# Performance work log

Measured on AMD Instinct MI355X. Metric: run time of the kernel, lower is better.

The kernel has to match this reference:

```python
"""Hybrid decoder layer with parallel head groups (Hymba-style integration).

Per layer (pre-RMSNorm residual sub-layers):
  1. token mixing: one combined input projection of RMSNorm(x) whose columns are
     partitioned between two head groups that read the same normalised input:
       - forgetting attention (FoX): 8 heads x 64, QK-norm, data-dependent
         forget-gate cumulative-sum logit bias, causal, swept in 128-query blocks
       - S5 diagonal state space: 512 channels in 32 groups of 16, each group
         driving one 64-dim complex-diagonal state (MIMO), ZOH discretisation,
         lax.associative_scan over positions, y = Re(C x) + D u, GELU then GLU
     each group output is RMS-normalised, concatenated, one output projection.
  2. cross-attention (4 heads x 256, QK-norm) into 256 memory tokens mem.
  3. gated MLP with a causal depthwise width-3 convolution on the gate branch
     before SiLU (ConvFFN / MixFFN style).
Inputs: x (BATCH, SEQ, D_MODEL), mem (BATCH, 256, D_MODEL), per-layer params
stacked on a leading DEPTH axis. Output: (BATCH, SEQ, D_MODEL).
"""
import math
import jax, jax.numpy as jnp
from jax import lax

D_MODEL = 1024
BATCH = 16
SEQ = 2048
DEPTH = 1

N_MEM = 256
FOX_WIDTH = D_MODEL // 2
HEAD_DIM = 64
N_FOX_HEADS = FOX_WIDTH // HEAD_DIM
Q_BLOCK = 128
S5_WIDTH = D_MODEL - FOX_WIDTH
S5_GROUP_CH = 16
S5_GROUPS = S5_WIDTH // S5_GROUP_CH
S5_STATE = 64
N_X_HEADS = 4
X_HEAD_DIM = D_MODEL // N_X_HEADS
D_FF = 128 * ((8 * D_MODEL // 3 + 127) // 128)
CONV_W = 3
IN_COLS = 3 * FOX_WIDTH + N_FOX_HEADS + S5_WIDTH
EPS = 1e-6


def _rms_norm(x, g):
    xf = x.astype(jnp.float32)
    y = xf * lax.rsqrt(jnp.mean(xf * xf, axis=-1, keepdims=True) + EPS)
    return (y * g.astype(jnp.float32)).astype(x.dtype)


def _fox_attention(q, k, v, log_f):
    """q, k, v: (B, H, L, Dh); log_f: (B, H, L) float32 log forget gates."""
    L = q.shape[2]
    c = jnp.cumsum(log_f, axis=-1)
    scale = HEAD_DIM ** -0.5
    outs = []
    for blk in range(L // Q_BLOCK):
        qs = blk * Q_BLOCK
        ke = qs + Q_BLOCK
        s = jnp.einsum('bhqd,bhkd->bhqk', q[:, :, qs:ke], k[:, :, :ke]).astype(jnp.float32) * scale
        s = s + c[:, :, qs:ke, None] - c[:, :, None, :ke]
        mask = jnp.arange(ke)[None, :] <= (qs + jnp.arange(Q_BLOCK))[:, None]
        s = jnp.where(mask, s, -jnp.inf)
        p = jax.nn.softmax(s, axis=-1).astype(v.dtype)
        outs.append(jnp.einsum('bhqk,bhkd->bhqd', p, v[:, :, :ke]))
    return jnp.concatenate(outs, axis=2)


def _cdiag_combine(left, right):
    """Associative combine for x_t = a_t * x_{t-1} + b_t with complex a, b as (re, im)."""
    a1r, a1i, b1r, b1i = left
    a2r, a2i, b2r, b2i = right
    ar = a2r * a1r - a2i * a1i
    ai = a2r * a1i + a2i * a1r
    br = a2r * b1r - a2i * b1i + b2r
    bi = a2r * b1i + a2i * b1r + b2i
    return (ar, ai, br, bi)


def _s5(u, a_re, a_im, log_dt, b_re, b_im, c_re, c_im, d):
    """u: (B, L, S5_WIDTH). Returns Re(C x_t) + D u_t, shape (B, L, S5_WIDTH), float32."""
    Bsz, L, _ = u.shape
    uf = u.astype(jnp.float32).reshape(Bsz, L, S5_GROUPS, S5_GROUP_CH)
    ar = a_re.astype(jnp.float32)
    ai = a_im.astype(jnp.float32)
    dt = jnp.exp(log_dt.astype(jnp.float32))[:, None]
    mag = jnp.exp(ar * dt)
    lb_r = mag * jnp.cos(ai * dt)
    lb_i = mag * jnp.sin(ai * dt)
    den = ar * ar + ai * ai
    nr = lb_r - 1.0
    coef_r = (nr * ar + lb_i * ai) / den
    coef_i = (lb_i * ar - nr * ai) / den
    br = b_re.astype(jnp.float32)
    bi = b_im.astype(jnp.float32)
    bb_r = coef_r[:, :, None] * br - coef_i[:, :, None] * bi
    bb_i = coef_r[:, :, None] * bi + coef_i[:, :, None] * br
    bu_r = jnp.einsum('blgc,gpc->lbgp', uf, bb_r)
    bu_i = jnp.einsum('blgc,gpc->lbgp', uf, bb_i)
    a_r = jnp.broadcast_to(lb_r[None, None], (L, 1, S5_GROUPS, S5_STATE))
    a_i = jnp.broadcast_to(lb_i[None, None], (L, 1, S5_GROUPS, S5_STATE))
    _, _, xr, xi = lax.associative_scan(_cdiag_combine, (a_r, a_i, bu_r, bu_i), axis=0)
    y = (jnp.einsum('lbgp,gcp->blgc', xr, c_re.astype(jnp.float32))
         - jnp.einsum('lbgp,gcp->blgc', xi, c_im.astype(jnp.float32))
         + d.astype(jnp.float32) * uf)
    return y.reshape(Bsz, L, S5_WIDTH)


def _causal_dwconv(a, w, b):
    """a: (B, L, C); w: (CONV_W, C), last tap multiplies the current position; b: (C,)."""
    L = a.shape[1]
    ap = jnp.pad(a, ((0, 0), (CONV_W - 1, 0), (0, 0)))
    out = b
    for i in range(CONV_W):
        out = out + w[i] * ap[:, i:i + L]
    return out


def setup_inputs(seed: int = 0) -> dict:
    key = jax.random.key(seed)
    ks = jax.random.split(key, 40)
    f32 = jnp.float32

    def nrm(k, shape, scale):
        return jax.random.normal(k, shape, f32) * scale

    def gain(k, shape):
        return 1.0 + 0.02 * jax.random.normal(k, shape, f32)

    Ld = DEPTH
    n_idx = jnp.arange(S5_STATE, dtype=f32)
    inp = {
        "x": jax.random.normal(ks[0], (BATCH, SEQ, D_MODEL), f32),
        "mem": jax.random.normal(ks[1], (BATCH, N_MEM, D_MODEL), f32),
        "norm_mix": gain(ks[2], (Ld, D_MODEL)),
        "w_in": nrm(ks[3], (Ld, D_MODEL, IN_COLS), D_MODEL ** -0.5),
        "fox_q_norm": gain(ks[4], (Ld, HEAD_DIM)),
        "fox_k_norm": gain(ks[5], (Ld, HEAD_DIM)),
        "fox_f_bias": 3.0 + 0.5 * jax.random.normal(ks[6], (Ld, N_FOX_HEADS), f32),
        "s5_a_re": -0.5 + 0.01 * jax.random.normal(ks[7], (Ld, S5_GROUPS, S5_STATE), f32),
        "s5_a_im": math.pi * n_idx[None, None, :] + 0.01 * jax.random.normal(ks[8], (Ld, S5_GROUPS, S5_STATE), f32),
        "s5_log_dt": jax.random.uniform(ks[9], (Ld, S5_GROUPS), f32, math.log(1e-3), math.log(1e-1)),
        "s5_b_re": nrm(ks[10], (Ld, S5_GROUPS, S5_STATE, S5_GROUP_CH), (2 * S5_GROUP_CH) ** -0.5),
        "s5_b_im": nrm(ks[11], (Ld, S5_GROUPS, S5_STATE, S5_GROUP_CH), (2 * S5_GROUP_CH) ** -0.5),
        "s5_c_re": nrm(ks[12], (Ld, S5_GROUPS, S5_GROUP_CH, S5_STATE), (2 * S5_STATE) ** -0.5),
        "s5_c_im": nrm(ks[13], (Ld, S5_GROUPS, S5_GROUP_CH, S5_STATE), (2 * S5_STATE) ** -0.5),
        "s5_d": nrm(ks[14], (Ld, S5_GROUPS, S5_GROUP_CH), 1.0),
        "s5_w_glu": nrm(ks[15], (Ld, S5_WIDTH, S5_WIDTH), S5_WIDTH ** -0.5),
        "s5_b_glu": nrm(ks[16], (Ld, S5_WIDTH), 0.02),
        "out_norm_fox": gain(ks[17], (Ld, FOX_WIDTH)),
        "out_norm_s5": gain(ks[18], (Ld, S5_WIDTH)),
        "w_out": nrm(ks[19], (Ld, D_MODEL, D_MODEL), D_MODEL ** -0.5),
        "norm_cross": gain(ks[20], (Ld, D_MODEL)),
        "norm_mem": gain(ks[21], (Ld, D_MODEL)),
        "w_xq": nrm(ks[22], (Ld, D_MODEL, D_MODEL), D_MODEL ** -0.5),
        "w_xkv": nrm(ks[23], (Ld, D_MODEL, 2 * D_MODEL), D_MODEL ** -0.5),
        "xq_norm": gain(ks[24], (Ld, X_HEAD_DIM)),
        "xk_norm": gain(ks[25], (Ld, X_HEAD_DIM)),
        "w_xo": nrm(ks[26], (Ld, D_MODEL, D_MODEL), D_MODEL ** -0.5),
        "norm_ffn": gain(ks[27], (Ld, D_MODEL)),
        "w_ffn_up": nrm(ks[28], (Ld, D_MODEL, 2 * D_FF), D_MODEL ** -0.5),
        "ffn_conv_w": nrm(ks[29], (Ld, CONV_W, D_FF), CONV_W ** -0.5),
        "ffn_conv_b": nrm(ks[30], (Ld, D_FF), 0.02),
        "w_ffn_down": nrm(ks[31], (Ld, D_FF, D_MODEL), D_FF ** -0.5),
    }
    return inp


def reference(x, mem, norm_mix, w_in, fox_q_norm, fox_k_norm, fox_f_bias,
              s5_a_re, s5_a_im, s5_log_dt, s5_b_re, s5_b_im, s5_c_re, s5_c_im,
              s5_d, s5_w_glu, s5_b_glu, out_norm_fox, out_norm_s5, w_out,
              norm_cross, norm_mem, w_xq, w_xkv, xq_norm, xk_norm, w_xo,
              norm_ffn, w_ffn_up, ffn_conv_w, ffn_conv_b, w_ffn_down):
    Bsz, L, _ = x.shape
    h = x
    for l in range(DEPTH):
        hn = _rms_norm(h, norm_mix[l])
        proj = hn @ w_in[l]
        q, k, v, f_logit, u = jnp.split(
            proj, [FOX_WIDTH, 2 * FOX_WIDTH, 3 * FOX_WIDTH, 3 * FOX_WIDTH + N_FOX_HEADS], axis=-1)
        q = _rms_norm(q.reshape(Bsz, L, N_FOX_HEADS, HEAD_DIM), fox_q_norm[l]).transpose(0, 2, 1, 3)
        k = _rms_norm(k.reshape(Bsz, L, N_FOX_HEADS, HEAD_DIM), fox_k_norm[l]).transpose(0, 2, 1, 3)
        v = v.reshape(Bsz, L, N_FOX_HEADS, HEAD_DIM).transpose(0, 2, 1, 3)
        log_f = jax.nn.log_sigmoid(f_logit.astype(jnp.float32) + fox_f_bias[l].astype(jnp.float32))
        fox = _fox_attention(q, k, v, log_f.transpose(0, 2, 1))
        fox = fox.transpose(0, 2, 1, 3).reshape(Bsz, L, FOX_WIDTH)

        y = _s5(u, s5_a_re[l], s5_a_im[l], s5_log_dt[l], s5_b_re[l], s5_b_im[l],
                s5_c_re[l], s5_c_im[l], s5_d[l])
        y = jax.nn.gelu(y)
        y = y * jax.nn.sigmoid(y @ s5_w_glu[l].astype(jnp.float32) + s5_b_glu[l].astype(jnp.float32))
        y = y.astype(h.dtype)

        mixed = jnp.concatenate([_rms_norm(fox, out_norm_fox[l]), _rms_norm(y, out_norm_s5[l])], axis=-1)
        h = h + mixed @ w_out[l]

        hn = _rms_norm(h, norm_cross[l])
        mn = _rms_norm(mem, norm_mem[l])
        xq = _rms_norm((hn @ w_xq[l]).reshape(Bsz, L, N_X_HEADS, X_HEAD_DIM), xq_norm[l])
        xk, xv = jnp.split(mn @ w_xkv[l], 2, axis=-1)
        xk = _rms_norm(xk.reshape(Bsz, N_MEM, N_X_HEADS, X_HEAD_DIM), xk_norm[l])
        xv = xv.reshape(Bsz, N_MEM, N_X_HEADS, X_HEAD_DIM)
        s = jnp.einsum('bqhd,bmhd->bhqm', xq, xk).astype(jnp.float32) * (X_HEAD_DIM ** -0.5)
        p = jax.nn.softmax(s, axis=-1).astype(xv.dtype)
        xo = jnp.einsum('bhqm,bmhd->bqhd', p, xv).reshape(Bsz, L, D_MODEL)
        h = h + xo @ w_xo[l]

        hn = _rms_norm(h, norm_ffn[l])
        gate, up = jnp.split(hn @ w_ffn_up[l], 2, axis=-1)
        gate = _causal_dwconv(gate, ffn_conv_w[l], ffn_conv_b[l])
        h = h + (jax.nn.silu(gate) * up) @ w_ffn_down[l]
    return h
```

## Files before the change

### kernel.hip

```cpp
#include <hip/hip_runtime.h>
#include <hip/hip_bf16.h>
#include <cstdio>
#include <cstdint>
#include <cmath>

constexpr int BATCH = 16, SEQ = 2048, DM = 1024, T = BATCH * SEQ;
constexpr int NMEM = 256, TM = BATCH * NMEM;
constexpr int FOXW = 512, HD = 64, NFH = 8;
constexpr int S5W = 512, S5G = 32, S5C = 16, S5P = 64;
constexpr int NXH = 4, XHD = 256;
constexpr int DFF = 2816;
constexpr int INCOLS = 2056;
constexpr float EPS = 1e-6f;
constexpr int TC = 32, NCH = SEQ / TC;
constexpr int UGP = TC * 16 + 128;
constexpr float LOG2E = 1.4426950408889634f;
constexpr float C2Q = 0.125f * LOG2E;

#define LAS __attribute__((address_space(3)))
typedef unsigned short bf16_t;
typedef short bf16x8 __attribute__((ext_vector_type(8)));
typedef float f32x4 __attribute__((ext_vector_type(4)));
typedef float f32x2 __attribute__((ext_vector_type(2)));
typedef unsigned u32x4 __attribute__((ext_vector_type(4)));
// ... 2 lines not shown
__device__ __forceinline__ unsigned f2bf(float f) { unsigned u = __builtin_bit_cast(unsigned, f); return (u + 0x7fffu + ((u >> 16) & 1u)) >> 16; }
typedef __bf16 bf16x2_hw __attribute__((ext_vector_type(2)));
__device__ __forceinline__ unsigned pk2(float lo, float hi) { f32x2 v = {lo, hi}; bf16x2_hw b = __builtin_convertvector(v, bf16x2_hw); return __builtin_bit_cast(unsigned, b); }
__device__ __forceinline__ float bflo(unsigned w) { return __builtin_bit_cast(float, w << 16); }
__device__ __forceinline__ float bfhi(unsigned w) { return __builtin_bit_cast(float, w & 0xffff0000u); }
__device__ __forceinline__ float wave_sum(float v) {
#pragma unroll
    for (int o = 1; o < 64; o <<= 1) v += __shfl_xor(v, o);
    return v;
}

__device__ __forceinline__ float red_fq(float v) {
    v += __builtin_bit_cast(float, __builtin_amdgcn_ds_swizzle(__builtin_bit_cast(int, v), 0x401F));
    float a = v, b = v;
    asm volatile("s_nop 1\n\tv_permlane32_swap_b32 %0, %1\n\ts_nop 1" : "+v"(a), "+v"(b));
    return a + b;
}

constexpr size_t MiB = 1u << 20;
constexpr size_t WS_WIN = 1 * MiB, WS_WGLU = 5 * MiB, WS_WOUT = 6 * MiB, WS_WXQ = 8 * MiB, WS_WXK = 10 * MiB, WS_WXV = 12 * MiB, WS_WXO = 14 * MiB,
                 WS_WUP = 16 * MiB, WS_WDN = 27 * MiB, WS_BTY = 33 * MiB, WS_BTE = 53 * MiB, WS_KTAB = 61 * MiB, WS_LB32 = 62 * MiB, WS_LOGF = 63 * MiB,
                 WS_CB = 64 * MiB, WS_SSQF = 65 * MiB, WS_SSQY = 66 * MiB, WS_SSQ1 = 67 * MiB, WS_SSQ2 = 69 * MiB, WS_SSQQ = 71 * MiB, WS_PSUM = 73 * MiB,
                 WS_SSQK = 75 * MiB, WS_SCK = 76 * MiB, WS_RS2 = 77 * MiB;
constexpr size_t WS_HN = 80 * MiB, WS_FOX = 80 * MiB, WS_Y1 = 112 * MiB, WS_QST = 80 * MiB, WS_H2B = 80 * MiB;
constexpr size_t WS_MN = 144 * MiB, WS_KST = 152 * MiB, WS_VT = 160 * MiB;
constexpr size_t WS_Q = 168 * MiB, WS_K = 200 * MiB, WS_V = 232 * MiB, WS_Y2 = 168 * MiB, WS_MIXN = 200 * MiB, WS_P = 168 * MiB;
constexpr size_t WS_UG = 264 * MiB, WS_EPART = 304 * MiB, WS_H1B = 264 * MiB, WS_XO = 336 * MiB;
constexpr size_t WS_G = 144 * MiB, WS_U = 320 * MiB, WS_END = 496 * MiB;

namespace pg8 {
constexpr int BM = 256, BK = 64, HALF = 128, HTB = HALF * BK * 2, STAGE_BYTES = 8 * HTB;
__device__ __forceinline__ int lds_byte(int r, int c) { const int st = (r >> 4) * 2 + (c >> 5), rr = r & 15, cc = c & 31, ob = rr * 64 + cc * 2; return st * 1024 + (ob ^ (((ob >> 9) & 1) << 5)); }
__device__ __forceinline__ void stage_rc(int b, int& R, int& C) { const int st = b / 1024, sb = b % 1024, swz = sb ^ (((sb >> 9) & 1) << 5); R = (st >> 1) * 16 + swz / 64; C = (st & 1) * 32 + (swz % 64) / 2; }
__device__ __forceinline__ int perm32(int rho) { const int n = rho >> 4, i = rho & 15; return 8 * (i >> 2) + 4 * n + (i & 3); }

struct Unit { int pm, pn; long offA, offB; };
struct Gemm { const bf16_t* A; const bf16_t* Bt; int lda, ldb, K; };

template <class Epi, class Sched>
__device__ __forceinline__ void gemm_phase(LAS unsigned char* lds, const Gemm g, const Sched& S, const Epi& E) {
    int tid = threadIdx.x; asm volatile("" : "+v"(tid));
    const int wid = __builtin_amdgcn_readfirstlane(tid >> 6), lane = tid & 63, wr = wid >> 2, wc = wid & 3, fr = lane & 15, fq = lane >> 4;
    const int K = g.K, nt = K / BK;
    unsigned voffA[2], voffB[2];
#pragma unroll
    for (int i = 0; i < 2; ++i) { int R, C; stage_rc(tid * 16 + i * 8192, R, C); const int Rb = (R & ~31) + perm32(R & 31);
        voffA[i] = (unsigned)(R * g.lda + C) * 2u; voffB[i] = (unsigned)(Rb * g.ldb + C) * 2u; }
    const size_t kstep = (size_t)(BK * 2);
    const size_t hstepA = (size_t)HALF * g.lda * 2, hstepB = (size_t)HALF * g.ldb * 2;
// ... 13 lines not shown
#define PG8_SCHED __builtin_amdgcn_sched_barrier(0)
    Unit cur, nxt; int ui = 0;
    if (!S.next(0, cur)) return;
    f32x4 acc[2][2][4][2];
#pragma unroll
    for (int a = 0; a < 2; ++a)
#pragma unroll
        for (int b = 0; b < 2; ++b)
#pragma unroll
            for (int m = 0; m < 4; ++m)
#pragma unroll
                for (int n = 0; n < 2; ++n) acc[a][b][m][n] = (f32x4){0.f, 0.f, 0.f, 0.f};
    bf16x8 At[4][2], B0[2][2], B1[2][2];
    const char* cA = (const char*)g.A + cur.offA; const char* cB = (const char*)g.Bt + cur.offB;
    PG8_STAGE(PG8_SB(0, 0), cB, voffB); PG8_STAGE(PG8_SB(0, 1), cB + hstepB, voffB); PG8_STAGE(PG8_SA(0, 0), cA, voffA); PG8_STAGE(PG8_SA(0, 1), cA + hstepA, voffA);
    if (wr == 1) PG8_BAR;
    PG8_WAIT_V(2); PG8_BAR;
    PG8_STAGE(PG8_SB(1, 0), cB + kstep, voffB); PG8_STAGE(PG8_SA(1, 0), cA + kstep, voffA); PG8_STAGE(PG8_SB(1, 1), cB + hstepB + kstep, voffB);
    PG8_WAIT_V(6); PG8_BAR;
    for (;;) {
        const bool has_next = S.next(ui + 1, nxt);
        const char* nA = has_next ? (const char*)g.A + nxt.offA : cA; const char* nB = has_next ? (const char*)g.Bt + nxt.offB : cB;
        for (int t = 0; t < nt; t += 2) {
            const bool last = (t == nt - 2);
            const char* a1 = cA + (size_t)(t + 1) * kstep;
            const char* a2 = last ? nA : cA + (size_t)(t + 2) * kstep; const char* b2 = last ? nB : cB + (size_t)(t + 2) * kstep;
            const char* a3 = a2 + kstep; const char* b3 = b2 + kstep;
            PG8_LDB(B0, 0, 0); PG8_LDB(B1, 0, 1); PG8_SCHED; PG8_LDA(At, 0, 0); PG8_STAGE(PG8_SA(1, 1), a1 + hstepA, voffA);
            PG8_WAIT_V(8); PG8_WAIT_L(0); PG8_BAR; PG8_MMA(0, 0, At, B0); PG8_MMA(0, 1, At, B1); PG8_BAR; PG8_SCHED;
            PG8_LDA(At, 0, 1); PG8_STAGE(PG8_SB(0, 0), b2, voffB); PG8_STAGE(PG8_SB(0, 1), b2 + hstepB, voffB); PG8_STAGE(PG8_SA(0, 0), a2, voffA);
            PG8_WAIT_V(8); PG8_WAIT_L(0); PG8_BAR; PG8_MMA(1, 0, At, B0); PG8_MMA(1, 1, At, B1); PG8_BAR; PG8_SCHED;
            PG8_LDB(B0, 1, 0); PG8_LDB(B1, 1, 1); PG8_SCHED; PG8_LDA(At, 1, 0); PG8_STAGE(PG8_SA(0, 1), a2 + hstepA, voffA);
            PG8_WAIT_V(8); PG8_WAIT_L(0); PG8_BAR; PG8_MMA(0, 0, At, B0); PG8_MMA(0, 1, At, B1); PG8_BAR; PG8_SCHED;
            PG8_LDA(At, 1, 1); PG8_STAGE(PG8_SB(1, 0), b3, voffB); PG8_STAGE(PG8_SB(1, 1), b3 + hstepB, voffB); PG8_STAGE(PG8_SA(1, 0), a3, voffA);
            PG8_WAIT_V(8); PG8_WAIT_L(0); PG8_BAR; PG8_MMA(1, 0, At, B0); PG8_MMA(1, 1, At, B1); PG8_BAR; PG8_SCHED;
        }
        if (wr == 0) PG8_BAR;
        { int fr2 = fr, fq2 = fq; asm volatile("" : "+v"(fr2), "+v"(fq2));
          E(acc, cur, wr, wc, fr2, fq2); }
        if (!has_next) break;
#pragma unroll
        for (int a = 0; a < 2; ++a)
#pragma unroll
            for (int b = 0; b < 2; ++b)
#pragma unroll
                for (int m = 0; m < 4; ++m)
// ... 39 lines not shown
            u.pm = gg * 4 + pmm; u.pn = pn;
            u.offA = (long)u.pm * 256 * UGP * 2; u.offB = ((long)gg * 512 + pn * 256) * UGP * 2;
        } else if constexpr (kind == OK_XS) {
            const int h = l & 3, pm = l >> 2, b = pm >> 3;
            u.pm = pm; u.pn = h;
            u.offA = ((long)pm * 256 * DM + h * 256) * 2; u.offB = ((long)b * 256 * DM + h * 256) * 2;
        } else {
            const int h = l & 3, pm = l >> 2, b = pm >> 3;
            u.pm = pm; u.pn = h;
            u.offA = ((long)pm * 256 * DM + h * 256) * 2; u.offB = ((long)h * 256 * TM + b * 256) * 2;
        }
        return true;
    }
};

enum EpiKind { EK_PROJ = 0, EK_MEMK, EK_MEMVT, EK_S5E, EK_S5Y, EK_GLU, EK_WOUT, EK_XQ, EK_XS, EK_XO, EK_WXO, EK_UP, EK_DOWN, EK_GATE, EK_UPACT, EK_UPC };
    __device__ __forceinline__ u32x4 pack8(const f32x4 a, const f32x4 b) { u32x4 w; w.x = pk2(a[0], a[1]); w.y = pk2(a[2], a[3]); w.z = pk2(b[0], b[1]); w.w = pk2(b[2], b[3]); return w; }
    __device__ __forceinline__ float gelu_t(float y) { const float z = 0.7978845608028654f * (y + 0.044715f * y * y * y); const float e = __expf(2.f * z); const float th = 1.f - 2.f / (e + 1.f); return 0.5f * y * (1.f + th); }
    __device__ __forceinline__ float sigm(float z) { return 1.f / (1.f + __expf(-z)); }
    __device__ __forceinline__ float ssq8(const f32x4 a, const f32x4 b) { return (a[0] * a[0] + a[1] * a[1]) + (a[2] * a[2] + a[3] * a[3]) + (b[0] * b[0] + b[1] * b[1]) + (b[2] * b[2] + b[3] * b[3]); }

template <int kind> struct Epi {
    void* p0; void* p1; void* p2; void* p3; const void* c0; const void* c1; const void* c2; LAS float* hx;
    __device__ __forceinline__ void operator()(const f32x4 (&acc)[2][2][4][2], const Unit& u, int wr, int wc, int fr, int fq) const {
        const int rbase = u.pm * 256 + wr * 64 + fr;
        const int cl0 = wc * 32 + 8 * fq;
        switch (kind) {
        case EK_PROJ: {
            const int pn = u.pn;
            if (pn < 4) {
                const bool isq = pn < 2; bf16_t* dst = (bf16_t*)(isq ? p0 : p1); const float* gptr = (const float*)(isq ? c0 : c1); const float post = isq ? C2Q : 1.f;
                const int head = 4 * (pn & 1) + wc;
#pragma unroll
                for (int ai = 0; ai < 2; ++ai)
#pragma unroll
                    for (int m = 0; m < 4; ++m) {
                        float ss = ssq8(acc[ai][0][m][0], acc[ai][0][m][1]) + ssq8(acc[ai][1][m][0], acc[ai][1][m][1]);
                        ss = red_fq(ss);
                        const float sc = rsqrtf(ss * (1.f / 64.f) + EPS) * post;
                        const size_t row = (size_t)(rbase + ai * 128 + m * 16);
#pragma unroll
                        for (int bj = 0; bj < 2; ++bj)
                            *(u32x4*)(dst + row * 512 + head * 64 + 32 * bj + 8 * fq) = pack8(acc[ai][bj][m][0] * sc * *(const f32x4*)(gptr + 32 * bj + 8 * fq), acc[ai][bj][m][1] * sc * *(const f32x4*)(gptr + 32 * bj + 8 * fq + 4));
                    }
            } else if (pn < 6) {
                bf16_t* dst = (bf16_t*)p2;
// ... 54 lines not shown
                        f32x4 a = acc[ai][bj][m][0], c = acc[ai][bj][m][1];
#pragma unroll
                        for (int j = 0; j < 4; ++j) { a[j] = gelu_t(a[j]); c[j] = gelu_t(c[j]); }
                        *(u32x4*)(dst + ((size_t)(b * SEQ + k * TC + tt)) * 512 + gI * 16 + cc) = pack8(a, c); } }
        } break;
        case EK_GLU: {
            bf16_t* dst = (bf16_t*)p0; float* sq = (float*)p1; const bf16_t* y1 = (const bf16_t*)c0; const float* bg = (const float*)c1;
            f32x4 bv[2][2];
#pragma unroll
            for (int bj = 0; bj < 2; ++bj)
#pragma unroll
                for (int n = 0; n < 2; ++n) bv[bj][n] = *(const f32x4*)(bg + u.pn * 256 + bj * 128 + cl0 + 4 * n);
#pragma unroll
            for (int ai = 0; ai < 2; ++ai)
#pragma unroll
                for (int m = 0; m < 4; ++m) { const size_t row = (size_t)(rbase + ai * 128 + m * 16); float ss = 0.f;
#pragma unroll
                    for (int bj = 0; bj < 2; ++bj) { const size_t off = row * 512 + u.pn * 256 + bj * 128 + cl0;
                        const u32x4 yv = *(const u32x4*)(y1 + off);
                        f32x4 a = acc[ai][bj][m][0] + bv[bj][0], c = acc[ai][bj][m][1] + bv[bj][1];
                        a[0] = bflo(yv.x) * sigm(a[0]); a[1] = bfhi(yv.x) * sigm(a[1]); a[2] = bflo(yv.y) * sigm(a[2]); a[3] = bfhi(yv.y) * sigm(a[3]);
                        c[0] = bflo(yv.z) * sigm(c[0]); c[1] = bfhi(yv.z) * sigm(c[1]); c[2] = bflo(yv.w) * sigm(c[2]); c[3] = bfhi(yv.w) * sigm(c[3]);
                        ss += ssq8(a, c);
                        *(u32x4*)(dst + off) = pack8(a, c); }
                    ss = red_fq(ss);
                    if (fq == 0) sq[row * 8 + u.pn * 4 + wc] = ss; }
        } break;
        case EK_WOUT: case EK_WXO: {
            bf16_t* hb = (bf16_t*)p1; float* sq = (float*)p2;
#pragma unroll
            for (int ai = 0; ai < 2; ++ai)
#pragma unroll
                for (int m = 0; m < 4; ++m) { const size_t row = (size_t)(rbase + ai * 128 + m * 16); float ss = 0.f;
#pragma unroll
                    for (int bj = 0; bj < 2; ++bj) { const size_t off = row * DM + u.pn * 256 + bj * 128 + cl0;
                        f32x4 a, c;
                        if (kind == EK_WOUT) { const float* base = (const float*)c0; a = acc[ai][bj][m][0] + *(const f32x4*)(base + off); c = acc[ai][bj][m][1] + *(const f32x4*)(base + off + 4); }
                        else { const u32x4 bv = *(const u32x4*)((const bf16_t*)c0 + off);
                            a = acc[ai][bj][m][0] + (f32x4){bflo(bv.x), bfhi(bv.x), bflo(bv.y), bfhi(bv.y)}; c = acc[ai][bj][m][1] + (f32x4){bflo(bv.z), bfhi(bv.z), bflo(bv.w), bfhi(bv.w)}; }
                        ss += ssq8(a, c);
                        *(u32x4*)(hb + off) = pack8(a, c); }
                    ss = red_fq(ss);
                    if (fq == 0) sq[row * 16 + u.pn * 4 + wc] = ss; }
        } break;
        case EK_XQ: {
            bf16_t* dst = (bf16_t*)p0; float* sq = (float*)p1; const float* gq = (const float*)c0; const float* gk = (const float*)c1;
            f32x4 gg[2][2];
#pragma unroll
            for (int bj = 0; bj < 2; ++bj)
#pragma unroll
                for (int n = 0; n < 2; ++n) gg[bj][n] = *(const f32x4*)(gq + bj * 128 + cl0 + 4 * n) * *(const f32x4*)(gk + bj * 128 + cl0 + 4 * n);
#pragma unroll
            for (int ai = 0; ai < 2; ++ai)
#pragma unroll
                for (int m = 0; m < 4; ++m) { const size_t row = (size_t)(rbase + ai * 128 + m * 16);
                    float ss = ssq8(acc[ai][0][m][0], acc[ai][0][m][1]) + ssq8(acc[ai][1][m][0], acc[ai][1][m][1]);
                    ss = red_fq(ss);
                    if (fq == 0) sq[row * 16 + u.pn * 4 + wc] = ss;
#pragma unroll
                    for (int bj = 0; bj < 2; ++bj) *(u32x4*)(dst + row * DM + u.pn * 256 + bj * 128 + cl0) = pack8(acc[ai][bj][m][0] * gg[bj][0], acc[ai][bj][m][1] * gg[bj][1]); }
// ... 86 lines not shown
#pragma unroll
                    for (int i = 0; i < 4; ++i) { gs[i] = acc[ai][0][m][0][i] * rs; gs[4 + i] = acc[ai][0][m][1][i] * rs; }
#pragma unroll
                    for (int i = 0; i < 8; ++i) { const float c1v = ROR1(gs[i]), c2v = ROR2(gs[i]);
                        const float g1 = (fr == 0) ? p1v[i] : c1v, g2 = (fr < 2) ? p2v[i] : c2v;
                        p1v[i] = c1v; p2v[i] = c2v;
                        const float z = bb[i] + w0[i] * g2 + w1[i] * g1 + w2[i] * gs[i];
                        const float uv = (i < 4 ? acc[ai][1][m][0][i & 3] : acc[ai][1][m][1][i & 3]) * rs;
                        r[i] = z * sigm(z) * uv; }
                    u32x4 o; o.x = pk2(r[0], r[1]); o.y = pk2(r[2], r[3]); o.z = pk2(r[4], r[5]); o.w = pk2(r[6], r[7]);
                    if (!(grp == 0 && m == 0 && fr < 2)) *(u32x4*)(A + row * DFF + j0) = o; } }
#undef ROR1
#undef ROR2
        } break;
        default: break;
        }
    }
};

namespace attn_body {
using bf16=__hip_bfloat16;
using s16x4=__attribute__((ext_vector_type(4)))short;
using f32x16=__attribute__((ext_vector_type(16)))float;
constexpr int NHEAD=NFH,D=64,ADM=NHEAD*D;
constexpr int NW=8,QBLK=32,QB=QBLK*NW,KVBLK=64,NQB=SEQ/QB;
__device__ __forceinline__ int crow(int r,int hi){return (r&3)+8*(r>>2)+4*hi;}
#define SBAR() __builtin_amdgcn_sched_barrier(0)
__device__ __forceinline__ void cmask(f32x16&p0,f32x16&p1,int jb,int qrel,int hi){
  const float NEG=-INFINITY; int kb=64*jb+4*hi;
  #pragma unroll
  for(int r=0;r<16;++r){int kv=kb+(r&3)+8*(r>>2); if(kv>qrel)p0[r]=NEG; if(kv+32>qrel)p1[r]=NEG;}
}
constexpr int NSLOT=3, SLOTB=8192;
constexpr int LDS_K=0, LDS_V=NSLOT*SLOTB, LDS_WS=2*NSLOT*SLOTB, LDS_OST=LDS_WS+NW*64*4, LDS_BYTES=LDS_OST+NW*4096;
constexpr int LDS_BIAS=86016;
__device__ __forceinline__ void glds16(const void*gsrc,unsigned lds_dst){unsigned keep;
  asm volatile("s_mov_b32 %0, m0\n\ts_mov_b32 m0, %2\n\ts_nop 0\n\tglobal_load_lds_dwordx4 %1, off\n\ts_mov_b32 m0, %0":"=&s"(keep):"v"(gsrc),"s"(lds_dst):"memory");}
__device__ __forceinline__ float max3f(float a,float b,float c){float r;asm("v_max3_f32 %0, %1, %2, %3":"=v"(r):"v"(a),"v"(b),"v"(c));return r;}
__device__ __forceinline__ float max2f(float a,float b){float r;asm("v_max_f32_e32 %0, %1, %2":"=v"(r):"v"(a),"v"(b));return r;}
__device__ __forceinline__ float fadd_s(float a,float b){float r;asm("v_add_f32_e32 %0, %1, %2":"=v"(r):"v"(a),"v"(b));return r;}
__device__ __forceinline__ float fsub_s(float a,float b){float r;asm("v_sub_f32_e32 %0, %1, %2":"=v"(r):"v"(a),"v"(b));return r;}
typedef float f32x2_t __attribute__((ext_vector_type(2))); typedef __bf16 bf16x2_t __attribute__((ext_vector_type(2)));
__device__ __forceinline__ unsigned cvtpk_s(float lo,float hi){f32x2_t v={lo,hi};bf16x2_t b=__builtin_convertvector(v,bf16x2_t);return __builtin_bit_cast(unsigned,b);}
#define WAIT_BAR(N) asm volatile("s_waitcnt vmcnt(" #N ") lgkmcnt(0)\n\ts_barrier":::"memory")

__device__ __forceinline__ void qkt(f32x16&p0,f32x16&p1,const char*Kslot,const bf16x8*qr,const f32x16&negm,int r32,int hi){
  const char*kb=Kslot+hi*1024+r32*16;
// ... 156 lines not shown
  }
  STEP(pB0,pB1,pA0,pA1,NT-1,false,false,false); RESC();
  { float sacc=pB0[0]+pB0[1]; _Pragma("unroll") for(int r=2;r<16;++r)sacc+=pB0[r]; _Pragma("unroll") for(int r=0;r<16;++r)sacc+=pB1[r]; l_reg+=sacc;
    pw0=(u32x4){PKW(pB0,0),PKW(pB0,2),PKW(pB0,4),PKW(pB0,6)};pw1=(u32x4){PKW(pB0,8),PKW(pB0,10),PKW(pB0,12),PKW(pB0,14)};pw2=(u32x4){PKW(pB1,0),PKW(pB1,2),PKW(pB1,4),PKW(pB1,6)};pw3=(u32x4){PKW(pB1,8),PKW(pB1,10),PKW(pB1,12),PKW(pB1,14)};
    SBAR(); pv(o,vb0+sl_cur,PAF(0),PAF(1),PAF(2),PAF(3)); }
  #undef PKW
  #undef PAF
  #undef VFR
  #undef PIN
  #undef MX3
  #undef GAPA
  #undef GAPB
  #undef EX
  #undef VRD
  #undef KRD
  #undef STEP
  #undef ENDW
  {auto rr=__builtin_amdgcn_permlane32_swap(__float_as_uint(l_reg),__float_as_uint(l_reg),false,false);l_reg=__uint_as_float(rr[0])+__uint_as_float(rr[1]);}
  if(hi==0)wsf[32+r32]=l_reg;asm volatile("s_waitcnt lgkmcnt(0)":::"memory");
  float rli[16];
  #pragma unroll
  for(int r=0;r<16;++r)rli[r]=__builtin_amdgcn_rcpf(wsf[32+crow(r,hi)]);
  int lane2=lane; asm volatile("":"+v"(lane2));
  bf16*Ow=O+(rowbase+q0+wid*QBLK)*ADM+h*D;
  { bf16*stg=(bf16*)(shm+LDS_OST)+wid*2048;
    #pragma unroll
    for(int r=0;r<16;++r){const int orow=crow(r,hi);
      #pragma unroll
      for(int d0=0;d0<2;++d0)stg[orow*64+d0*32+r32]=__float2bfloat16(o[d0][r]*rli[r]);}
    asm volatile("s_waitcnt lgkmcnt(0)":::"memory");
    #pragma unroll
    for(int i=0;i<4;++i){const int row=i*8+(lane2>>3),ch=lane2&7; const u32x4 v=*(const u32x4*)(stg+row*64+ch*8); *(u32x4*)(Ow+(long)row*ADM+ch*8)=v;
      float s=(bflo(v.x)*bflo(v.x)+bfhi(v.x)*bfhi(v.x))+(bflo(v.y)*bflo(v.y)+bfhi(v.y)*bfhi(v.y))+(bflo(v.z)*bflo(v.z)+bfhi(v.z)*bfhi(v.z))+(bflo(v.w)*bflo(v.w)+bfhi(v.w)*bfhi(v.w));
      s+=__shfl_xor(s,1); s+=__shfl_xor(s,2); s+=__shfl_xor(s,4);
      if(ch==0)SSQ[(rowbase+q0+wid*QBLK+row)*NHEAD+h]=s; } }
  asm volatile("s_waitcnt lgkmcnt(0)\n\ts_barrier":::"memory");
  #undef DMA_K
  #undef DMA_V
  #undef CMASK
  #undef START
  #undef RESC
  #undef ROT
}
#undef SBAR
#undef WAIT_BAR
}

constexpr int RING_BYTES = 131072;
constexpr int LDS_TOTAL = 147456;
struct Args { const float* in[32]; float* out; unsigned char* ws; };
typedef const float* const __attribute__((address_space(4)))* InTab;
enum In { I_X = 0, I_MEM, I_NORM_MIX, I_W_IN, I_FQN, I_FKN, I_FBIAS, I_ARE, I_AIM, I_LOGDT, I_BRE, I_BIM, I_CRE, I_CIM, I_D, I_WGLU, I_BGLU, I_ONF, I_ONS, I_WOUT,
          I_NCROSS, I_NMEM, I_WXQ, I_WXKV, I_XQN, I_XKN, I_WXO, I_NFFN, I_WUP, I_CONVW, I_CONVB, I_WDN };

struct TJob { const float* W; int ldw, col0, ncols, K; const float* kg; const float* kg2; bf16_t* WT; int mapid, rowoff, items; };
// ... 283 lines not shown
    if (ON(3)) {
        KA
        pg8::Gemm g{WSB(WS_MN), WSB(WS_WXK), DM, DM, DM}; GOrder<OK_PLAIN> S; S.init(TM / 256, 4, G, bx, DM, DM);
        Epi<EK_MEMK> E{ws + WS_KST, ws + WS_SSQK, nullptr, nullptr, nullptr, nullptr, nullptr};
        pg8::gemm_phase(L, g, S, E);
    }
    if (ON(4)) {
        KA
        pg8::Gemm g{WSB(WS_WXV), WSB(WS_MN), DM, DM, DM}; GOrder<OK_PLAIN> S; S.init(4, TM / 256, G, (bx + 128) % G, DM, DM);
        Epi<EK_MEMVT> E{ws + WS_VT, nullptr, nullptr, nullptr, nullptr, nullptr, nullptr};
        pg8::gemm_phase(L, g, S, E);
        SYNC(4);
    }
    if (ON(5)) {
        KA
        const int vcu = (G % 8 == 0) ? (bx % 8) * (G / 8) + bx / 8 : bx;
        float skip_th; { const int ln = threadIdx.x & 63; float gq = fabsf(in[I_FQN][ln]), gk = fabsf(in[I_FKN][ln]);
#pragma unroll
            for (int o = 1; o < 64; o <<= 1) { gq = fmaxf(gq, __shfl_xor(gq, o)); gk = fmaxf(gk, __shfl_xor(gk, o)); }
            skip_th = 2.f * (64.f * C2Q * gq * gk) + 40.f; }
        for (int L2 = vcu; L2 < BATCH * NFH * 2; L2 += G) { const int bh = L2 >> 1, s = L2 & 1;
            for (int i = 0; i < 4; ++i) { const int qb = (i == 0) ? s : (i == 1) ? 3 - s : (i == 2) ? 4 + s : 7 - s;
                attn_body::attn_unit<8>(bh >> 3, bh & 7, qb, (const attn_body::bf16*)(ws + WS_Q), (const attn_body::bf16*)(ws + WS_K), (const attn_body::bf16*)(ws + WS_V),
                                        (attn_body::bf16*)(ws + WS_FOX), (const float*)(ws + WS_CB), (float*)(ws + WS_SSQF), (char*)lds, skip_th); } }
    }
    if (ON(6)) {
        KA
        pg8::Gemm g{WSB(WS_UG), WSB(WS_BTE), UGP, 512, 256}; GOrder<OK_S5E> S; S.init(256, 1, G, bx, UGP, 512);
        Epi<EK_S5E> E{ws + WS_EPART, nullptr, nullptr, nullptr, nullptr, nullptr, nullptr};
        pg8::gemm_phase(L, g, S, E);
        SYNC(6);
    }
    if (ON(7)) {
        KA
        IDS
        const float* kt = (const float*)(ws + WS_KTAB); bf16_t* bty = (bf16_t*)(ws + WS_BTY);
        for (int idx = gt; idx < S5G * 512 * 64; idx += NGT) {
            const int half = idx & 1, ss = (idx >> 1) & 31, nn = (idx >> 6) & 511, gI = idx >> 15; const int tt = nn >> 4, c = nn & 15;
            u32x4 w = (u32x4){0u, 0u, 0u, 0u};
            if (ss <= tt) { const float* src = kt + ((size_t)((gI * TC + (tt - ss)) * 16 + c)) * 16 + half * 8; const f32x4 k0 = *(const f32x4*)src, k1 = *(const f32x4*)(src + 4);
                w.x = pk2(k0[0], k0[1]); w.y = pk2(k0[2], k0[3]); w.z = pk2(k1[0], k1[1]); w.w = pk2(k1[2], k1[3]); }
            *(u32x4*)(bty + ((size_t)gI * 512 + nn) * UGP + ss * 16 + half * 8) = w; }
        const float* ep = (const float*)(ws + WS_EPART); const float* lb = (const float*)(ws + WS_LB32); bf16_t* ug = (bf16_t*)(ws + WS_UG);
        for (int idx = gt; idx < S5G * BATCH * S5P; idx += NGT) { const int p = idx & 63, gb = idx >> 6, gI = gb >> 4;
            const float lr = lb[(gI * 64 + p) * 2], li = lb[(gI * 64 + p) * 2 + 1]; float sr = 0.f, si = 0.f;
            for (int k0 = 0; k0 < NCH; k0 += 16) {
                f32x2 e0[16], e1[16];
#pragma unroll
                for (int j = 0; j < 16; ++j) { const size_t row = (size_t)gb * NCH + k0 + j; e0[j] = *(const f32x2*)(ep + row * 128 + 2 * p); e1[j] = *(const f32x2*)(ep + (size_t)32768 * 128 + row * 128 + 2 * p); }
#pragma unroll
                for (int j = 0; j < 16; ++j) { const size_t row = (size_t)gb * NCH + k0 + j;
                    *(unsigned*)(ug + row * UGP + 512 + 2 * p) = pk2(sr, si);
                    const float nr = lr * sr - li * si + (e0[j][0] + e1[j][0]), ni = lr * si + li * sr + (e0[j][1] + e1[j][1]); sr = nr; si = ni; } } }
        SYNC(7);
    }
    if (ON(8)) {
        KA
        pg8::Gemm g{WSB(WS_UG), WSB(WS_BTY), UGP, UGP, UGP}; GOrder<OK_S5Y> S; S.init(256, 1, G, bx, UGP, UGP);
        Epi<EK_S5Y> E{ws + WS_Y1, nullptr, nullptr, nullptr, nullptr, nullptr, nullptr};
        pg8::gemm_phase(L, g, S, E);
        SYNC(8);
    }
    if (ON(9)) {
        KA
        pg8::Gemm g{WSB(WS_Y1), WSB(WS_WGLU), 512, 512, 512}; GOrder<OK_PLAIN> S; S.init(T / 256, 2, G, bx, 512, 512);
        Epi<EK_GLU> E{ws + WS_Y2, ws + WS_SSQY, nullptr, nullptr, ws + WS_Y1, in[I_BGLU], nullptr};
        pg8::gemm_phase(L, g, S, E);
        SYNC(9);
    }
    if (ON(10)) {
        KA
        IDS
        const float* sf = (const float*)(ws + WS_SSQF); const float* sy = (const float*)(ws + WS_SSQY);
        const bf16_t* fox = WSB(WS_FOX); const bf16_t* y2 = WSB(WS_Y2); bf16_t* mx = (bf16_t*)(ws + WS_MIXN);
        {
            f32x4 a0, a1, b0, b1; u32x4 f, y;
#define NRM_LOAD(mm) do { a0 = *(const f32x4*)(sf + (size_t)(mm) * 8); a1 = *(const f32x4*)(sf + (size_t)(mm) * 8 + 4); b0 = *(const f32x4*)(sy + (size_t)(mm) * 8); b1 = *(const f32x4*)(sy + (size_t)(mm) * 8 + 4); \
                f = *(const u32x4*)(fox + (size_t)(mm) * 512 + lane * 8); y = *(const u32x4*)(y2 + (size_t)(mm) * 512 + lane * 8); } while (0)
            if (gw < T) NRM_LOAD(gw);
            for (int m = gw; m < T; m += NGW) {
                const float rf = rsqrtf((((a0[0] + a0[1]) + (a0[2] + a0[3])) + ((a1[0] + a1[1]) + (a1[2] + a1[3]))) * (1.f / 512.f) + EPS);
                const float ry = rsqrtf((((b0[0] + b0[1]) + (b0[2] + b0[3])) + ((b1[0] + b1[1]) + (b1[2] + b1[3]))) * (1.f / 512.f) + EPS);
                u32x4 of, oy;
                of.x = pk2(bflo(f.x) * rf, bfhi(f.x) * rf); of.y = pk2(bflo(f.y) * rf, bfhi(f.y) * rf); of.z = pk2(bflo(f.z) * rf, bfhi(f.z) * rf); of.w = pk2(bflo(f.w) * rf, bfhi(f.w) * rf);
                oy.x = pk2(bflo(y.x) * ry, bfhi(y.x) * ry); oy.y = pk2(bflo(y.y) * ry, bfhi(y.y) * ry); oy.z = pk2(bflo(y.z) * ry, bfhi(y.z) * ry); oy.w = pk2(bflo(y.w) * ry, bfhi(y.w) * ry);
                if (m + NGW < T) NRM_LOAD(m + NGW);
                *(u32x4*)(mx + (size_t)m * DM + lane * 8) = of; *(u32x4*)(mx + (size_t)m * DM + 512 + lane * 8) = oy; }
#undef NRM_LOAD
        }
        SYNC(10);
    }
    if (ON(11)) {
        KA
        pg8::Gemm g{WSB(WS_MIXN), WSB(WS_WOUT), DM, DM, DM}; GOrder<OK_PLAIN> S; S.init(T / 256, 4, G, bx, DM, DM);
        Epi<EK_WOUT> E{nullptr, ws + WS_H1B, ws + WS_SSQ1, nullptr, in[I_X], nullptr, nullptr};
        pg8::gemm_phase(L, g, S, E);
        SYNC(11);
    }
    if (ON(12)) {
        KA
        IDS
        const float* sk = (const float*)(ws + WS_SSQK); float* sck = (float*)(ws + WS_SCK);
        for (int idx = gt; idx < TM * 4; idx += NGT) { const int key = idx >> 2, h = idx & 3; const f32x4 q = *(const f32x4*)(sk + (size_t)key * 16 + h * 4);
            sck[(size_t)h * TM + key] = rsqrtf(((q[0] + q[1]) + (q[2] + q[3])) * (1.f / 256.f) + EPS); }
        pg8::Gemm g{WSB(WS_H1B), WSB(WS_WXQ), DM, DM, DM}; GOrder<OK_PLAIN> S; S.init(T / 256, 4, G, bx, DM, DM);
        Epi<EK_XQ> E{ws + WS_QST, ws + WS_SSQQ, nullptr, nullptr, in[I_XQN], in[I_XKN], nullptr};
        pg8::gemm_phase(L, g, S, E);
        SYNC(12);
    }
    if (ON(13)) {
        KA
        pg8::Gemm g{WSB(WS_QST), WSB(WS_KST), DM, DM, 256}; GOrder<OK_XS> S; S.init(512, 1, G, bx, DM, DM);
        Epi<EK_XS> E{ws + WS_P, ws + WS_PSUM, nullptr, nullptr, ws + WS_SSQ1, ws + WS_SSQQ, ws + WS_SCK};
        pg8::gemm_phase(L, g, S, E);
        SYNC(13);
    }
    if (ON(14)) {
        KA
// ... 67 lines not shown
```

Baseline: 1.352 ms.

## Fold per-group RMS normalisation into output projection GEMM, drop normalize phase

The FoX attention and GLU epilogues now write unnormalised outputs straight into the two halves of the concatenated mix buffer, and the standalone phase 10 that rescaled both halves is removed. The out-projection GEMM instead scales its accumulators by rf/ry at the K midpoint (the FoX half) and by ry in the epilogue. This saves one full read-write pass over a T×1024 bf16 tensor and a grid sync. In exchange the GEMM consumes unnormalised bf16 inputs, which shifts rounding, and it does extra rsqrt loads in the inner loop.

```diff
diff --git a/kernel.hip b/kernel.hip
--- a/kernel.hip
+++ b/kernel.hip
@@ -48,9 +48,9 @@
                  WS_WUP = 16 * MiB, WS_WDN = 27 * MiB, WS_BTY = 33 * MiB, WS_BTE = 53 * MiB, WS_KTAB = 61 * MiB, WS_LB32 = 62 * MiB, WS_LOGF = 63 * MiB,
                  WS_CB = 64 * MiB, WS_SSQF = 65 * MiB, WS_SSQY = 66 * MiB, WS_SSQ1 = 67 * MiB, WS_SSQ2 = 69 * MiB, WS_SSQQ = 71 * MiB, WS_PSUM = 73 * MiB,
                  WS_SSQK = 75 * MiB, WS_SCK = 76 * MiB, WS_RS2 = 77 * MiB;
-constexpr size_t WS_HN = 80 * MiB, WS_FOX = 80 * MiB, WS_Y1 = 112 * MiB, WS_QST = 80 * MiB, WS_H2B = 80 * MiB;
+constexpr size_t WS_HN = 80 * MiB, WS_MIXN = 80 * MiB, WS_Y1 = 304 * MiB, WS_QST = 80 * MiB, WS_H2B = 80 * MiB;
 constexpr size_t WS_MN = 144 * MiB, WS_KST = 152 * MiB, WS_VT = 160 * MiB;
-constexpr size_t WS_Q = 168 * MiB, WS_K = 200 * MiB, WS_V = 232 * MiB, WS_Y2 = 168 * MiB, WS_MIXN = 200 * MiB, WS_P = 168 * MiB;
+constexpr size_t WS_Q = 168 * MiB, WS_K = 200 * MiB, WS_V = 232 * MiB, WS_P = 168 * MiB;
 constexpr size_t WS_UG = 264 * MiB, WS_EPART = 304 * MiB, WS_H1B = 264 * MiB, WS_XO = 336 * MiB;
 constexpr size_t WS_G = 144 * MiB, WS_U = 320 * MiB, WS_END = 496 * MiB;
 
@@ -110,6 +110,7 @@
         const bool has_next = S.next(ui + 1, nxt);
         const char* nA = has_next ? (const char*)g.A + nxt.offA : cA; const char* nB = has_next ? (const char*)g.Bt + nxt.offB : cB;
         for (int t = 0; t < nt; t += 2) {
+            if constexpr (Epi::MID) { if (t == nt / 2) { int fr2 = fr; asm volatile("" : "+v"(fr2)); E.mid(acc, cur, wr, fr2); } }
             const bool last = (t == nt - 2);
             const char* a1 = cA + (size_t)(t + 1) * kstep;
             const char* a2 = last ? nA : cA + (size_t)(t + 2) * kstep; const char* b2 = last ? nB : cB + (size_t)(t + 2) * kstep;
@@ -195,6 +196,18 @@
 
 template <int kind> struct Epi {
     void* p0; void* p1; void* p2; void* p3; const void* c0; const void* c1; const void* c2; LAS float* hx;
+    static constexpr bool MID = (kind == EK_WOUT);
+    __device__ __forceinline__ static float rs8(const float* s, size_t row) { const f32x4 a0 = *(const f32x4*)(s + row * 8), a1 = *(const f32x4*)(s + row * 8 + 4); return rsqrtf((((a0[0] + a0[1]) + (a0[2] + a0[3])) + ((a1[0] + a1[1]) + (a1[2] + a1[3]))) * (1.f / 512.f) + EPS); }
+    __device__ __forceinline__ void mid(f32x4 (&acc)[2][2][4][2], const Unit& u, int wr, int fr) const {
+        const float* sf = (const float*)c1; const float* sy = (const float*)c2;
+#pragma unroll
+        for (int ai = 0; ai < 2; ++ai)
+#pragma unroll
+            for (int m = 0; m < 4; ++m) { const size_t row = (size_t)(u.pm * 256 + wr * 64 + fr + ai * 128 + m * 16);
+                const float ratio = rs8(sf, row) / rs8(sy, row);
+#pragma unroll
+                for (int bj = 0; bj < 2; ++bj) { acc[ai][bj][m][0] = acc[ai][bj][m][0] * ratio; acc[ai][bj][m][1] = acc[ai][bj][m][1] * ratio; } }
+    }
     __device__ __forceinline__ void operator()(const f32x4 (&acc)[2][2][4][2], const Unit& u, int wr, int wc, int fr, int fq) const {
         const int rbase = u.pm * 256 + wr * 64 + fr;
         const int cl0 = wc * 32 + 8 * fq;
@@ -295,7 +308,7 @@
                         a[0] = bflo(yv.x) * sigm(a[0]); a[1] = bfhi(yv.x) * sigm(a[1]); a[2] = bflo(yv.y) * sigm(a[2]); a[3] = bfhi(yv.y) * sigm(a[3]);
                         c[0] = bflo(yv.z) * sigm(c[0]); c[1] = bfhi(yv.z) * sigm(c[1]); c[2] = bflo(yv.w) * sigm(c[2]); c[3] = bfhi(yv.w) * sigm(c[3]);
                         ss += ssq8(a, c);
-                        *(u32x4*)(dst + off) = pack8(a, c); }
+                        *(u32x4*)(dst + row * DM + 512 + u.pn * 256 + bj * 128 + cl0) = pack8(a, c); }
                     ss = red_fq(ss);
                     if (fq == 0) sq[row * 8 + u.pn * 4 + wc] = ss; }
         } break;
@@ -308,7 +321,7 @@
 #pragma unroll
                     for (int bj = 0; bj < 2; ++bj) { const size_t off = row * DM + u.pn * 256 + bj * 128 + cl0;
                         f32x4 a, c;
-                        if (kind == EK_WOUT) { const float* base = (const float*)c0; a = acc[ai][bj][m][0] + *(const f32x4*)(base + off); c = acc[ai][bj][m][1] + *(const f32x4*)(base + off + 4); }
+                        if (kind == EK_WOUT) { const float* base = (const float*)c0; const float rsy = rs8((const float*)c2, row); a = acc[ai][bj][m][0] * rsy + *(const f32x4*)(base + off); c = acc[ai][bj][m][1] * rsy + *(const f32x4*)(base + off + 4); }
                         else { const u32x4 bv = *(const u32x4*)((const bf16_t*)c0 + off);
                             a = acc[ai][bj][m][0] + (f32x4){bflo(bv.x), bfhi(bv.x), bflo(bv.y), bfhi(bv.y)}; c = acc[ai][bj][m][1] + (f32x4){bflo(bv.z), bfhi(bv.z), bflo(bv.w), bfhi(bv.w)}; }
                         ss += ssq8(a, c);
@@ -441,7 +454,7 @@
 using bf16=__hip_bfloat16;
 using s16x4=__attribute__((ext_vector_type(4)))short;
 using f32x16=__attribute__((ext_vector_type(16)))float;
-constexpr int NHEAD=NFH,D=64,ADM=NHEAD*D;
+constexpr int NHEAD=NFH,D=64,ADM=NHEAD*D,OPITCH=1024;
 constexpr int NW=8,QBLK=32,QB=QBLK*NW,KVBLK=64,NQB=SEQ/QB;
 __device__ __forceinline__ int crow(int r,int hi){return (r&3)+8*(r>>2)+4*hi;}
 #define SBAR() __builtin_amdgcn_sched_barrier(0)
@@ -644,7 +657,7 @@
   #pragma unroll
   for(int r=0;r<16;++r)rli[r]=__builtin_amdgcn_rcpf(wsf[32+crow(r,hi)]);
   int lane2=lane; asm volatile("":"+v"(lane2));
-  bf16*Ow=O+(rowbase+q0+wid*QBLK)*ADM+h*D;
+  bf16*Ow=O+(rowbase+q0+wid*QBLK)*OPITCH+h*D;
   { bf16*stg=(bf16*)(shm+LDS_OST)+wid*2048;
     #pragma unroll
     for(int r=0;r<16;++r){const int orow=crow(r,hi);
@@ -652,7 +665,7 @@
       for(int d0=0;d0<2;++d0)stg[orow*64+d0*32+r32]=__float2bfloat16(o[d0][r]*rli[r]);}
     asm volatile("s_waitcnt lgkmcnt(0)":::"memory");
     #pragma unroll
-    for(int i=0;i<4;++i){const int row=i*8+(lane2>>3),ch=lane2&7; const u32x4 v=*(const u32x4*)(stg+row*64+ch*8); *(u32x4*)(Ow+(long)row*ADM+ch*8)=v;
+    for(int i=0;i<4;++i){const int row=i*8+(lane2>>3),ch=lane2&7; const u32x4 v=*(const u32x4*)(stg+row*64+ch*8); *(u32x4*)(Ow+(long)row*OPITCH+ch*8)=v;
       float s=(bflo(v.x)*bflo(v.x)+bfhi(v.x)*bfhi(v.x))+(bflo(v.y)*bflo(v.y)+bfhi(v.y)*bfhi(v.y))+(bflo(v.z)*bflo(v.z)+bfhi(v.z)*bfhi(v.z))+(bflo(v.w)*bflo(v.w)+bfhi(v.w)*bfhi(v.w));
       s+=__shfl_xor(s,1); s+=__shfl_xor(s,2); s+=__shfl_xor(s,4);
       if(ch==0)SSQ[(rowbase+q0+wid*QBLK+row)*NHEAD+h]=s; } }
@@ -982,7 +995,7 @@
         for (int L2 = vcu; L2 < BATCH * NFH * 2; L2 += G) { const int bh = L2 >> 1, s = L2 & 1;
             for (int i = 0; i < 4; ++i) { const int qb = (i == 0) ? s : (i == 1) ? 3 - s : (i == 2) ? 4 + s : 7 - s;
                 attn_body::attn_unit<8>(bh >> 3, bh & 7, qb, (const attn_body::bf16*)(ws + WS_Q), (const attn_body::bf16*)(ws + WS_K), (const attn_body::bf16*)(ws + WS_V),
-                                        (attn_body::bf16*)(ws + WS_FOX), (const float*)(ws + WS_CB), (float*)(ws + WS_SSQF), (char*)lds, skip_th); } }
+                                        (attn_body::bf16*)(ws + WS_MIXN), (const float*)(ws + WS_CB), (float*)(ws + WS_SSQF), (char*)lds, skip_th); } }
     }
     if (ON(6)) {
         KA
@@ -1024,36 +1037,14 @@
     if (ON(9)) {
         KA
         pg8::Gemm g{WSB(WS_Y1), WSB(WS_WGLU), 512, 512, 512}; GOrder<OK_PLAIN> S; S.init(T / 256, 2, G, bx, 512, 512);
-        Epi<EK_GLU> E{ws + WS_Y2, ws + WS_SSQY, nullptr, nullptr, ws + WS_Y1, in[I_BGLU], nullptr};
+        Epi<EK_GLU> E{ws + WS_MIXN, ws + WS_SSQY, nullptr, nullptr, ws + WS_Y1, in[I_BGLU], nullptr};
         pg8::gemm_phase(L, g, S, E);
         SYNC(9);
     }
-    if (ON(10)) {
-        KA
-        IDS
-        const float* sf = (const float*)(ws + WS_SSQF); const float* sy = (const float*)(ws + WS_SSQY);
-        const bf16_t* fox = WSB(WS_FOX); const bf16_t* y2 = WSB(WS_Y2); bf16_t* mx = (bf16_t*)(ws + WS_MIXN);
-        {
-            f32x4 a0, a1, b0, b1; u32x4 f, y;
-#define NRM_LOAD(mm) do { a0 = *(const f32x4*)(sf + (size_t)(mm) * 8); a1 = *(const f32x4*)(sf + (size_t)(mm) * 8 + 4); b0 = *(const f32x4*)(sy + (size_t)(mm) * 8); b1 = *(const f32x4*)(sy + (size_t)(mm) * 8 + 4); \
-                f = *(const u32x4*)(fox + (size_t)(mm) * 512 + lane * 8); y = *(const u32x4*)(y2 + (size_t)(mm) * 512 + lane * 8); } while (0)
-            if (gw < T) NRM_LOAD(gw);
-            for (int m = gw; m < T; m += NGW) {
-                const float rf = rsqrtf((((a0[0] + a0[1]) + (a0[2] + a0[3])) + ((a1[0] + a1[1]) + (a1[2] + a1[3]))) * (1.f / 512.f) + EPS);
-                const float ry = rsqrtf((((b0[0] + b0[1]) + (b0[2] + b0[3])) + ((b1[0] + b1[1]) + (b1[2] + b1[3]))) * (1.f / 512.f) + EPS);
-                u32x4 of, oy;
-                of.x = pk2(bflo(f.x) * rf, bfhi(f.x) * rf); of.y = pk2(bflo(f.y) * rf, bfhi(f.y) * rf); of.z = pk2(bflo(f.z) * rf, bfhi(f.z) * rf); of.w = pk2(bflo(f.w) * rf, bfhi(f.w) * rf);
-                oy.x = pk2(bflo(y.x) * ry, bfhi(y.x) * ry); oy.y = pk2(bflo(y.y) * ry, bfhi(y.y) * ry); oy.z = pk2(bflo(y.z) * ry, bfhi(y.z) * ry); oy.w = pk2(bflo(y.w) * ry, bfhi(y.w) * ry);
-                if (m + NGW < T) NRM_LOAD(m + NGW);
-                *(u32x4*)(mx + (size_t)m * DM + lane * 8) = of; *(u32x4*)(mx + (size_t)m * DM + 512 + lane * 8) = oy; }
-#undef NRM_LOAD
-        }
-        SYNC(10);
-    }
     if (ON(11)) {
         KA
         pg8::Gemm g{WSB(WS_MIXN), WSB(WS_WOUT), DM, DM, DM}; GOrder<OK_PLAIN> S; S.init(T / 256, 4, G, bx, DM, DM);
-        Epi<EK_WOUT> E{nullptr, ws + WS_H1B, ws + WS_SSQ1, nullptr, in[I_X], nullptr, nullptr};
+        Epi<EK_WOUT> E{nullptr, ws + WS_H1B, ws + WS_SSQ1, nullptr, in[I_X], ws + WS_SSQF, ws + WS_SSQY};
         pg8::gemm_phase(L, g, S, E);
         SYNC(11);
     }
```

Result: no change. 1.332 ms (-1.4%).
